# Performance work log

Hardware: AMD Instinct MI355X
Metric: run time of the kernel (lower is better)

## Reference

```python
import jax, jax.numpy as jnp
from jax import lax

D_MODEL = 2048
BATCH = 4
SEQ = 2048
DEPTH = 4

GRID_W = 64
CTX_LEN = 256
N_MIXERS = 3
EPS = 1e-6
NEG_INF = -1e30

D_FF = ((8 * D_MODEL // 3 + 255) // 256) * 256

GLA_HEADS = 4
GLA_DK = D_MODEL // 2
GLA_DV = D_MODEL
GLA_DK_HEAD = GLA_DK // GLA_HEADS
GLA_DV_HEAD = GLA_DV // GLA_HEADS
GLA_RANK = 16
GLA_TAU = 16.0
GLA_CHUNK = 64
GLA_IN = 2 * GLA_DK + 2 * GLA_DV + 2 * GLA_RANK

SWA_HEAD_DIM = 64
SWA_HEADS = D_MODEL // SWA_HEAD_DIM
SWA_KV_HEADS = 4
SWA_GROUP = SWA_HEADS // SWA_KV_HEADS
SWA_WINDOW = 128
SWA_BLOCK = 128
SWA_IN = (SWA_HEADS + 2 * SWA_KV_HEADS) * SWA_HEAD_DIM
ROPE_BASE = 10000.0

GMLP_WIDTH = D_MODEL
GMLP_CHUNK = 128
GMLP_GROUPS = 16
GMLP_GROUP_DIM = GMLP_WIDTH // GMLP_GROUPS

N_A = (DEPTH + 2) // 3
N_B = (DEPTH + 1) // 3
N_C = DEPTH // 3


F32 = jnp.float32


def rmsnorm(x, g):
    xf = x.astype(F32)
    y = xf * lax.rsqrt(jnp.mean(xf * xf, axis=-1, keepdims=True) + EPS)
    return (y * g.astype(F32)).astype(x.dtype)


def layernorm(x, g, b):
    xf = x.astype(F32)
    mu = jnp.mean(xf, axis=-1, keepdims=True)
    var = jnp.mean(jnp.square(xf - mu), axis=-1, keepdims=True)
    return ((xf - mu) * lax.rsqrt(var + EPS) * g.astype(F32) + b.astype(F32)).astype(x.dtype)


def swiglu(h, w1, w3, w2):
    return (jax.nn.silu(h @ w1) * (h @ w3)) @ w2


def axial_rope_tables(n_tokens):
    rows = n_tokens // GRID_W
    quarter = SWA_HEAD_DIM // 4
    inv_freq = ROPE_BASE ** (-jnp.arange(quarter, dtype=F32) / quarter)
    row = jnp.repeat(jnp.arange(rows), GRID_W).astype(F32)
    col = jnp.tile(jnp.arange(GRID_W), rows).astype(F32)
    ang_r = row[:, None] * inv_freq
    ang_c = col[:, None] * inv_freq
    ang = jnp.concatenate([ang_r, ang_r, ang_c, ang_c], axis=-1)
    return jnp.cos(ang), jnp.sin(ang)


def apply_axial_rope(x, cos, sin):
    half, quarter = SWA_HEAD_DIM // 2, SWA_HEAD_DIM // 4

    def rot_half(a):
        return jnp.concatenate([-a[..., quarter:], a[..., :quarter]], axis=-1)

    rot = jnp.concatenate([rot_half(x[..., :half]), rot_half(x[..., half:])], axis=-1)
    return (x * cos + rot * sin).astype(x.dtype)


def gla_chunk_scan(q, k, v, g, s0):
    B, H, T, DK = q.shape
    n = T // GLA_CHUNK

    def split(a):
        return a.reshape(B, H, n, GLA_CHUNK, a.shape[-1]).transpose(2, 0, 1, 3, 4)

    mask = jnp.tril(jnp.ones((GLA_CHUNK, GLA_CHUNK), bool))[:, :, None]

    def step(s, inp):
        qc, kc, vc, gc = inp
        b = jnp.cumsum(gc.astype(F32), axis=2)
        o_inter = jnp.einsum('bhik,bhkv->bhiv', qc * jnp.exp(b), s)
        diff = b[:, :, :, None, :] - b[:, :, None, :, :]
        decay = jnp.where(mask, jnp.exp(jnp.where(mask, diff, 0.0)), 0.0)
        att = jnp.einsum('bhik,bhjk,bhijk->bhij', qc, kc, decay)
        o_intra = jnp.einsum('bhij,bhjv->bhiv', att, vc)
        b_last = b[:, :, -1:, :]
        s_new = (jnp.exp(b_last[:, :, 0, :])[..., None] * s
                 + jnp.einsum('bhjk,bhjv->bhkv', kc * jnp.exp(b_last - b), vc))
        return s_new, o_inter + o_intra

    s_fin, o = lax.scan(step, s0, (split(q), split(k), split(v), split(g)))
    return o.transpose(1, 2, 0, 3, 4).reshape(B, H, T, v.shape[-1]), s_fin


def gla_mixer(hx, hc, w_in, wa2, ba, onorm_g, wo, need_ctx):
    B, L, _ = hx.shape
    Lc = hc.shape[1]
    h = jnp.concatenate([hc, hx], axis=1)
    T = Lc + L
    p = h @ w_in
    q, k, v, og, a_f, a_b = jnp.split(
        p, [GLA_DK, 2 * GLA_DK, 2 * GLA_DK + GLA_DV, 2 * GLA_DK + 2 * GLA_DV,
            2 * GLA_DK + 2 * GLA_DV + GLA_RANK], axis=-1)

    def heads(a):
        return a.reshape(B, T, GLA_HEADS, -1).transpose(0, 2, 1, 3)

    q = heads(q) * (GLA_DK_HEAD ** -0.5)
    k, v = heads(k), heads(v)

    def log_decay(a, d):
        return heads(jax.nn.log_sigmoid((a @ wa2[d] + ba[d]).astype(F32)) / GLA_TAU)

    g_f, g_b = log_decay(a_f, 0), log_decay(a_b, 1)
    s0 = jnp.zeros((B, GLA_HEADS, GLA_DK_HEAD, GLA_DV_HEAD), F32)
    o_f, _ = gla_chunk_scan(q, k, v, g_f, s0)

    def rev(a):
        return jnp.concatenate([jnp.flip(a[:, :, :Lc], 2), jnp.flip(a[:, :, Lc:], 2)], axis=2)

    o_b, _ = gla_chunk_scan(rev(q), rev(k), rev(v), rev(g_b), s0)
    o = o_f + rev(o_b)
    o = rmsnorm(o, onorm_g.reshape(GLA_HEADS, 1, GLA_DV_HEAD))
    o = o.transpose(0, 2, 1, 3).reshape(B, T, GLA_DV).astype(hx.dtype) * jax.nn.silu(og)
    yx = o[:, Lc:] @ wo
    yc = (o[:, :Lc] @ wo) if need_ctx else None
    return yx, yc


def sink_softmax(logits, sink):
    s = jnp.broadcast_to(sink.astype(F32).reshape(SWA_KV_HEADS, SWA_GROUP, 1, 1),
                         logits.shape[:-1] + (1,))
    return jax.nn.softmax(jnp.concatenate([s, logits], axis=-1), axis=-1)[..., 1:]


def swa_mixer(hx, hc, w_in, sink, wo, cos, sin, need_ctx):
    B, L, _ = hx.shape
    Lc = hc.shape[1]
    scale = SWA_HEAD_DIM ** -0.5
    nq, nk = SWA_HEADS * SWA_HEAD_DIM, SWA_KV_HEADS * SWA_HEAD_DIM

    def proj(h):
        p = h @ w_in
        n = h.shape[1]
        q = p[..., :nq].reshape(B, n, SWA_KV_HEADS, SWA_GROUP, SWA_HEAD_DIM)
        k = p[..., nq:nq + nk].reshape(B, n, SWA_KV_HEADS, SWA_HEAD_DIM)
        v = p[..., nq + nk:].reshape(B, n, SWA_KV_HEADS, SWA_HEAD_DIM)
        return q, k, v

    qc, kc, vc = proj(hc)
    qx, kx, vx = proj(hx)
    qx = apply_axial_rope(qx, cos[:, None, None, :], sin[:, None, None, :]) * scale
    kx = apply_axial_rope(kx, cos[:, None, :], sin[:, None, :])
    qc = qc * scale

    pad = ((0, 0), (SWA_WINDOW, SWA_WINDOW), (0, 0), (0, 0))
    kx_p, vx_p = jnp.pad(kx, pad), jnp.pad(vx, pad)
    span = SWA_BLOCK + 2 * SWA_WINDOW

    def block(j):
        start = j * SWA_BLOCK
        qb = lax.dynamic_slice_in_dim(qx, start, SWA_BLOCK, axis=1)
        kb = lax.dynamic_slice_in_dim(kx_p, start, span, axis=1)
        vb = lax.dynamic_slice_in_dim(vx_p, start, span, axis=1)
        qpos = start + jnp.arange(SWA_BLOCK)
        kpos = start - SWA_WINDOW + jnp.arange(span)
        valid = ((jnp.abs(qpos[:, None] - kpos[None, :]) <= SWA_WINDOW)
                 & (kpos[None, :] >= 0) & (kpos[None, :] < L))
        lw = jnp.where(valid, jnp.einsum('bqkgd,bskd->bkgqs', qb, kb).astype(F32), NEG_INF)
        lc = jnp.einsum('bqkgd,bskd->bkgqs', qb, kc).astype(F32)
        p = sink_softmax(jnp.concatenate([lc, lw], axis=-1), sink).astype(vb.dtype)
        return (jnp.einsum('bkgqs,bskd->bqkgd', p[..., :Lc], vc)
                + jnp.einsum('bkgqs,bskd->bqkgd', p[..., Lc:], vb))

    o = lax.map(block, jnp.arange(L // SWA_BLOCK))
    o = jnp.moveaxis(o, 0, 1).reshape(B, L, nq)
    yx = o @ wo
    yc = None
    if need_ctx:
        pc = sink_softmax(jnp.einsum('bqkgd,bskd->bkgqs', qc, kc).astype(F32), sink).astype(vc.dtype)
        oc = jnp.einsum('bkgqs,bskd->bqkgd', pc, vc).reshape(B, Lc, nq)
        yc = oc @ wo
    return yx, yc


def gmlp_mixer(h, w_in, ln_g, ln_b, ws, bs, wo):
    B, T, _ = h.shape
    p = jax.nn.gelu(h @ w_in)
    u, v = p[..., :GMLP_WIDTH], p[..., GMLP_WIDTH:]
    v = layernorm(v, ln_g, ln_b)
    vg = v.reshape(B, T // GMLP_CHUNK, GMLP_CHUNK, GMLP_GROUPS, GMLP_GROUP_DIM)
    mixed = jnp.einsum('gij,bnjgc->bnigc', ws, vg) + bs.T[None, None, :, :, None]
    return (u * mixed.reshape(B, T, GMLP_WIDTH)) @ wo


def setup_inputs(seed: int = 0) -> dict:
    key = jax.random.key(seed)
    ks = jax.random.split(key, 26)
    D, F = D_MODEL, D_FF
    nrm = jax.random.normal
    return {
        "x": nrm(ks[0], (BATCH, SEQ, D), F32),
        "c": nrm(ks[1], (BATCH, D), F32),
        "ctx": nrm(ks[2], (BATCH, CTX_LEN, D), F32),
        "c_ctx": nrm(ks[3], (D,), F32),
        "ada_w": nrm(ks[4], (DEPTH, D, 6 * D), F32) * (0.5 * D ** -0.5),
        "ada_b": nrm(ks[5], (DEPTH, 6 * D), F32) * 0.02,
        "norm_g": 1.0 + 0.05 * nrm(ks[6], (DEPTH, 4, D), F32),
        "ffn_w1": nrm(ks[7], (DEPTH, D, F), F32) * D ** -0.5,
        "ffn_w3": nrm(ks[8], (DEPTH, D, F), F32) * D ** -0.5,
        "ffn_w2": nrm(ks[9], (DEPTH, F, D), F32) * F ** -0.5,
        "gla_w_in": nrm(ks[10], (N_A, D, GLA_IN), F32) * D ** -0.5,
        "gla_wa2": nrm(ks[11], (N_A, 2, GLA_RANK, GLA_DK), F32) * GLA_RANK ** -0.5,
        "gla_ba": nrm(ks[12], (N_A, 2, GLA_DK), F32) * 0.1,
        "gla_onorm_g": 1.0 + 0.05 * nrm(ks[13], (N_A, GLA_DV), F32),
        "gla_wo": nrm(ks[14], (N_A, GLA_DV, D), F32) * GLA_DV ** -0.5,
        "attn_w_in": nrm(ks[15], (N_B, D, SWA_IN), F32) * D ** -0.5,
        "attn_sink": nrm(ks[16], (N_B, SWA_HEADS), F32) * 0.5,
        "attn_wo": nrm(ks[17], (N_B, SWA_HEADS * SWA_HEAD_DIM, D), F32) * (SWA_HEADS * SWA_HEAD_DIM) ** -0.5,
        "gmlp_w_in": nrm(ks[18], (N_C, D, 2 * GMLP_WIDTH), F32) * D ** -0.5,
        "gmlp_ln_g": 1.0 + 0.05 * nrm(ks[19], (N_C, GMLP_WIDTH), F32),
        "gmlp_ln_b": 0.02 * nrm(ks[20], (N_C, GMLP_WIDTH), F32),
        "gmlp_ws": nrm(ks[21], (N_C, GMLP_GROUPS, GMLP_CHUNK, GMLP_CHUNK), F32) * GMLP_CHUNK ** -0.5,
        "gmlp_bs": 1.0 + 0.1 * nrm(ks[22], (N_C, GMLP_GROUPS, GMLP_CHUNK), F32),
        "gmlp_wo": nrm(ks[23], (N_C, GMLP_WIDTH, D), F32) * GMLP_WIDTH ** -0.5,
    }


def reference(x, c, ctx, c_ctx, ada_w, ada_b, norm_g, ffn_w1, ffn_w3, ffn_w2,
              gla_w_in, gla_wa2, gla_ba, gla_onorm_g, gla_wo,
              attn_w_in, attn_sink, attn_wo,
              gmlp_w_in, gmlp_ln_g, gmlp_ln_b, gmlp_ws, gmlp_bs, gmlp_wo):
    L = x.shape[1]
    cos, sin = axial_rope_tables(L)
    cx = ctx
    for i in range(DEPTH):
        last = i == DEPTH - 1
        kind, slot = i % N_MIXERS, i // N_MIXERS
        mod_x = (jax.nn.silu(c) @ ada_w[i] + ada_b[i])[:, None, :]
        mod_c = (jax.nn.silu(c_ctx) @ ada_w[i] + ada_b[i])[None, None, :]
        shm, scm, gm, shf, scf, gf = jnp.split(mod_x, 6, axis=-1)
        shm_c, scm_c, gm_c, shf_c, scf_c, gf_c = jnp.split(mod_c, 6, axis=-1)

        hx = rmsnorm(x, norm_g[i, 0]) * (1.0 + scm) + shm
        hc = rmsnorm(cx, norm_g[i, 0]) * (1.0 + scm_c) + shm_c
        if kind == 0:
            yx, yc = gla_mixer(hx, hc, gla_w_in[slot], gla_wa2[slot], gla_ba[slot],
                               gla_onorm_g[slot], gla_wo[slot], not last)
        elif kind == 1:
            yx, yc = swa_mixer(hx, hc, attn_w_in[slot], attn_sink[slot], attn_wo[slot],
                               cos, sin, not last)
# ... rest of the reference not shown
```

## Files before the change

kernel.hip:

```cpp
#define MK_ONE_LAUNCH 1
#include <hip/hip_runtime.h>
#include <cstdio>
#include <cstdint>

#define LAS __attribute__((address_space(3)))
#define GAS __attribute__((address_space(1)))

namespace pg8 {
#define PG8_LAS __attribute__((address_space(3)))
typedef unsigned short bf16_t;
typedef short bf16x8 __attribute__((ext_vector_type(8)));
typedef float f32x4 __attribute__((ext_vector_type(4)));
typedef float f32x2 __attribute__((ext_vector_type(2)));
typedef unsigned u32x4 __attribute__((ext_vector_type(4)));
typedef unsigned u32x2 __attribute__((ext_vector_type(2)));
constexpr int BM = 256, BK = 64, HALF = 128, HTB = HALF * BK * 2  , STAGE_BYTES = 8 * HTB, NXCD = 8, WGM = 4;

__host__ __device__ __forceinline__ int lds_byte(int r, int c) { const int st = (r >> 4) * 2 + (c >> 5), rr = r & 15, cc = c & 31, ob = rr * 64 + cc * 2; return st * 1024 + (ob ^ (((ob >> 9) & 1) << 5)); }
__host__ __device__ __forceinline__ void stage_rc(int b, int& R, int& C) { const int st = b / 1024, sb = b % 1024, swz = sb ^ (((sb >> 9) & 1) << 5); R = (st >> 1) * 16 + swz / 64; C = (st & 1) * 32 + (swz % 64) / 2; }
__host__ __device__ __forceinline__ int perm32(int rho) { const int n = rho >> 4, i = rho & 15; return 8 * (i >> 2) + 4 * n + (i & 3); }

struct Unit { int pm, pn, k0, nt, part; };
struct Gemm { const bf16_t* A; const bf16_t* Bt; int M, N, K, ldk; };

struct Sched {
    int nM, nN, nwg, G, c, skip;
    __device__ __forceinline__ void init(int nM_, int nN_, int G_, int c_, int skip_) { nM = nM_; nN = nN_; nwg = nM * nN; G = G_; c = c_; skip = skip_; one = 0; opm = 0; opn = 0; dual = 0; se = 0; so = 0; }
    int one, opm, opn;
    int dual, se, so;
    __device__ __forceinline__ void init_one(bool valid, int pm_, int pn_) { nM = nN = nwg = G = c = skip = 0; dual = 0; se = 0; so = 0; one = valid ? 1 : -1; opm = pm_; opn = pn_; }
    __device__ __forceinline__ bool next(int i, Unit& u) const {
        u.k0 = 0; u.nt = 0; u.part = -1;
        if (one) { if (one < 0 || i > 0) return false; u.pm = opm; u.pn = opn; return true; }
        if (dual && i >= 1) { if (i > 1) return false; const int sl = c & 7; u.pm = 9 * (c >> 6); u.pn = (c >> 3) & 7; u.part = sl; u.nt = (sl & 1) ? so : se; u.k0 = 64 * ((sl >> 1) * (se + so) + (sl & 1) * se); return true; }
        const long L = (long)i * G + c; if (L >= nwg) return false;
        int wgid = (int)L; { const int q = nwg / NXCD, r = nwg % NXCD, xcd = wgid % NXCD, off = wgid / NXCD; wgid = (xcd < r ? xcd * (q + 1) : r * (q + 1) + (xcd - r) * q) + off; }
        const int nig = WGM * nN, gid = wgid / nig, fm = gid * WGM, gsz = (nM - fm) < WGM ? (nM - fm) : WGM;
        int pm = fm + ((wgid % nig) % gsz); u.pn = (wgid % nig) / gsz;
        if (skip) pm = pm + (pm >> 3) + 1;
        u.pm = pm; return true;
    }
    __device__ __forceinline__ void a_ready(const Unit&) const {}
    __device__ __forceinline__ void done(const Unit&) const {}
};

typedef __bf16 bf16x2_t __attribute__((ext_vector_type(2)));
__device__ __forceinline__ unsigned cvt_pk_bf16(float lo, float hi) { const f32x2 v = {lo, hi}; const bf16x2_t b = __builtin_convertvector(v, bf16x2_t); return __builtin_bit_cast(unsigned, b); }
__device__ __forceinline__ float silu_f(float x) { return x * __builtin_amdgcn_rcpf(1.0f + __builtin_amdgcn_exp2f(-1.44269504f * x)); }
__device__ __forceinline__ float gelu_tanh_f(float x) { const float z = 0.7978845608f * (x + 0.044715f * x * x * x); return x * __builtin_amdgcn_rcpf(1.0f + __builtin_amdgcn_exp2f(-2.88539008f * z)); }
__device__ __forceinline__ u32x4 pack8(const f32x4& a, const f32x4& b) { u32x4 w; w.x = cvt_pk_bf16(a[0], a[1]); w.y = cvt_pk_bf16(a[2], a[3]); w.z = cvt_pk_bf16(b[0], b[1]); w.w = cvt_pk_bf16(b[2], b[3]); return w; }
__device__ __forceinline__ u32x2 pack4(const f32x4& a) { u32x2 w; w.x = cvt_pk_bf16(a[0], a[1]); w.y = cvt_pk_bf16(a[2], a[3]); return w; }

struct EpiF32 {
    static constexpr bool PERM = false, AFTER_DRAIN = false;
    float* C; int ldc;
    __device__ __forceinline__ void operator()(const f32x4 (&acc)[2][2][4][2], const Unit& u, int wr, int wc, int fr, int fq) const {
        const int row0 = u.pm * BM + wr * 64 + fr, col0 = u.pn * BM + wc * 32 + 4 * fq;
#pragma unroll
        for (int ai = 0; ai < 2; ++ai)
#pragma unroll
            for (int m = 0; m < 4; ++m) { float* rowp = C + (size_t)(row0 + ai * HALF + m * 16) * ldc + col0;
#pragma unroll
                for (int bj = 0; bj < 2; ++bj)
#pragma unroll
                    for (int n = 0; n < 2; ++n) *(f32x4*)(rowp + bj * HALF + n * 16) = acc[ai][bj][m][n]; }
    }
};
struct EpiY {
    static constexpr bool PERM = true, AFTER_DRAIN = false;
    bf16_t* Y; bf16_t* P; int ldc;
    __device__ __forceinline__ void operator()(const f32x4 (&acc)[2][2][4][2], const Unit& u, int wr, int wc, int fr, int fq) const {
        const int col0 = u.pn * BM + wc * 32 + 8 * fq;
        bf16_t* base; int row0;
        if (u.part >= 0) { base = P + (size_t)u.part * 1024 * ldc; row0 = (u.pm / 9) * BM + wr * 64 + fr; } else { base = Y; row0 = u.pm * BM + wr * 64 + fr; }
#pragma unroll
        for (int ai = 0; ai < 2; ++ai)
#pragma unroll
            for (int m = 0; m < 4; ++m) { bf16_t* rowp = base + (size_t)(row0 + ai * HALF + m * 16) * ldc + col0;
#pragma unroll
                for (int bj = 0; bj < 2; ++bj) *(u32x4*)(rowp + bj * HALF) = pack8(acc[ai][bj][m][0], acc[ai][bj][m][1]); }
    }
};
struct EpiUp {
    static constexpr bool PERM = true, AFTER_DRAIN = false;
    bf16_t* H; int ldc;
    __device__ __forceinline__ void operator()(const f32x4 (&acc)[2][2][4][2], const Unit& u, int wr, int wc, int fr, int fq) const {
        const int row0 = u.pm * BM + wr * 64 + fr, col0 = u.pn * HALF + wc * 32 + 8 * fq;
#pragma unroll
        for (int ai = 0; ai < 2; ++ai)
#pragma unroll
            for (int m = 0; m < 4; ++m) { bf16_t* rowp = H + (size_t)(row0 + ai * HALF + m * 16) * ldc + col0;
                f32x4 v0, v1;
#pragma unroll
                for (int j = 0; j < 4; ++j) { v0[j] = silu_f(acc[ai][0][m][0][j]) * acc[ai][1][m][0][j]; v1[j] = silu_f(acc[ai][0][m][1][j]) * acc[ai][1][m][1][j]; }
                *(u32x4*)rowp = pack8(v0, v1); }
    }
};
struct EpiGlaIn {
    static constexpr bool PERM = true, AFTER_DRAIN = false;
    bf16_t *Q, *K, *V, *OG; float* A32;
    __device__ __forceinline__ void operator()(const f32x4 (&acc)[2][2][4][2], const Unit& u, int wr, int wc, int fr, int fq) const {
        const int row0 = u.pm * BM + wr * 64 + fr, pn = u.pn;
        if (pn == 24) {
            if (wc == 0) {
#pragma unroll
                for (int ai = 0; ai < 2; ++ai)
#pragma unroll
                    for (int m = 0; m < 4; ++m) { float* ap = A32 + (size_t)(row0 + ai * HALF + m * 16) * 32 + 8 * fq; *(f32x4*)ap = acc[ai][0][m][0]; *(f32x4*)(ap + 4) = acc[ai][0][m][1]; }
            }
            return;
        }
        bf16_t* base; int ldc, colt; float sc = 1.0f; bool act = false;
        if (pn < 4) { base = Q; ldc = 1024; colt = pn * BM; sc = 0.0625f; }
        else if (pn < 8) { base = K; ldc = 1024; colt = (pn - 4) * BM; }
        else if (pn < 16) { base = V; ldc = 2048; colt = (pn - 8) * BM; }
        else { base = OG; ldc = 2048; colt = (pn - 16) * BM; act = true; }
        const int col0 = colt + wc * 32 + 8 * fq;
#pragma unroll
        for (int ai = 0; ai < 2; ++ai)
#pragma unroll
            for (int m = 0; m < 4; ++m) { bf16_t* rowp = base + (size_t)(row0 + ai * HALF + m * 16) * ldc + col0;
#pragma unroll
                for (int bj = 0; bj < 2; ++bj) { f32x4 v0 = acc[ai][bj][m][0] * sc, v1 = acc[ai][bj][m][1] * sc;
                    if (act) {
#pragma unroll
                        for (int j = 0; j < 4; ++j) { v0[j] = silu_f(v0[j]); v1[j] = silu_f(v1[j]); } }
                    *(u32x4*)(rowp + bj * HALF) = pack8(v0, v1); } }
    }
};
struct EpiSwaIn {
    static constexpr bool PERM = false, AFTER_DRAIN = false;
    bf16_t *SQ, *SK, *SV; const float* ropeC; const float* ropeS;
    __device__ __forceinline__ void operator()(const f32x4 (&acc)[2][2][4][2], const Unit& u, int wr, int wc, int fr, int fq) const {
        const int row0 = u.pm * BM + wr * 64 + fr, pn = u.pn;
        bf16_t* base; int ldc, colt; float sc = 1.0f; const bool rope = true;
        if (pn < 8) { base = SQ; ldc = 2048; colt = pn * BM; sc = 0.125f * 1.4426950408889634f; }
        else if (pn == 8) { base = SK; ldc = 256; colt = 0; }
        else {
#pragma unroll
            for (int ai = 0; ai < 2; ++ai)
#pragma unroll
                for (int m = 0; m < 4; ++m) { const int row = row0 + ai * HALF + m * 16, b = row / 2304, t = row - b * 2304;
#pragma unroll
                    for (int bj = 0; bj < 2; ++bj)
#pragma unroll
                        for (int n = 0; n < 2; ++n) { const int c0 = bj * HALF + wc * 32 + n * 16 + 4 * fq; const u32x2 w = pack4(acc[ai][bj][m][n]);
                            bf16_t* vp = SV + ((size_t)(b * 4 + (c0 >> 6)) * 64 + (c0 & 63)) * 2304 + t;
                            vp[0] = (bf16_t)(w.x & 0xffffu); vp[2304] = (bf16_t)(w.x >> 16); vp[2 * 2304] = (bf16_t)(w.y & 0xffffu); vp[3 * 2304] = (bf16_t)(w.y >> 16); } }
            return;
        }
        const int col0 = colt + wc * 32 + 4 * fq, half = wc & 1;
#pragma unroll
        for (int ai = 0; ai < 2; ++ai)
#pragma unroll
            for (int m = 0; m < 4; ++m) { const int row = row0 + ai * HALF + m * 16, t = row % 2304; bf16_t* rowp = base + (size_t)row * ldc + col0;
                f32x4 cs = (f32x4){1.f, 1.f, 1.f, 1.f}, sn = (f32x4){0.f, 0.f, 0.f, 0.f};
                if (rope && t >= 256) { const int tl = t - 256, pos = half ? (tl & 63) : (tl >> 6); cs = *(const f32x4*)(ropeC + pos * 16 + 4 * fq); sn = *(const f32x4*)(ropeS + pos * 16 + 4 * fq); }
#pragma unroll
                for (int bj = 0; bj < 2; ++bj) { const f32x4 x0 = acc[ai][bj][m][0], x1 = acc[ai][bj][m][1];
                    const f32x4 o0 = (x0 * cs - x1 * sn) * sc, o1 = (x1 * cs + x0 * sn) * sc;
                    *(u32x2*)(rowp + bj * HALF) = pack4(o0); *(u32x2*)(rowp + bj * HALF + 16) = pack4(o1); } }
    }
};
struct EpiGmlpIn {
    static constexpr bool PERM = true, AFTER_DRAIN = false;
    bf16_t *U, *V;
    __device__ __forceinline__ void operator()(const f32x4 (&acc)[2][2][4][2], const Unit& u, int wr, int wc, int fr, int fq) const {
        const int row0 = u.pm * BM + wr * 64 + fr, pn = u.pn;
        bf16_t* base = pn < 8 ? U : V; const int col0 = (pn & 7) * BM + wc * 32 + 8 * fq;
#pragma unroll
        for (int ai = 0; ai < 2; ++ai)
#pragma unroll
            for (int m = 0; m < 4; ++m) { bf16_t* rowp = base + (size_t)(row0 + ai * HALF + m * 16) * 2048 + col0;
#pragma unroll
                for (int bj = 0; bj < 2; ++bj) { f32x4 v0, v1;
#pragma unroll
                    for (int j = 0; j < 4; ++j) { v0[j] = gelu_tanh_f(acc[ai][bj][m][0][j]); v1[j] = gelu_tanh_f(acc[ai][bj][m][1][j]); }
                    *(u32x4*)(rowp + bj * HALF) = pack8(v0, v1); } }
    }
};

template <class Epi, class Sched, bool ALIGN_EPI = false, bool SP2 = false>
__device__ __forceinline__ void gemm_phase(PG8_LAS unsigned char* lds, const Gemm g, const Sched& S, const Epi& E) {
    int tid_l = threadIdx.x; asm volatile("" : "+v"(tid_l));
    const int tid = tid_l, wid = __builtin_amdgcn_readfirstlane(tid >> 6), lane = tid & 63, wr = wid >> 2, wc = wid & 3, fr = lane & 15, fq = lane >> 4;
    const int K = g.K, nt = K / BK, LDK = g.ldk;
    unsigned voffA[2], voffB[2];
#pragma unroll
// ... 62 lines not shown
            PG8_WAIT_V(8); PG8_WAIT_L(0); PG8_BAR; PG8_MMA(0, 0, At, B0); PG8_MMA(0, 1, At, B1); PG8_BAR; PG8_SCHED;
            PG8_LDA(At, 1, 1); PG8_STAGE(PG8_SB(1, 0), b3, voffB); PG8_STAGE(PG8_SB(1, 1), b3 + hstep, voffB); PG8_STAGE(PG8_SA(1, 0), a3, voffA);
            PG8_WAIT_V(8); PG8_WAIT_L(0); PG8_BAR; PG8_MMA(1, 0, At, B0); PG8_MMA(1, 1, At, B1); PG8_BAR; PG8_SCHED;
            } else {
            PG8_LDB(B0, 0, 0); PG8_SCHED; PG8_LDA(At, 0, 0); PG8_STAGE(PG8_SA(1, 1), a1 + hstep, voffA);
            PG8_WAIT_L(8); PG8_BAR; PG8_WAIT_L(0); PG8_MMA(0, 0, At, B0); PG8_BAR; PG8_SCHED;
            PG8_LDB(B1, 0, 1); PG8_STAGE(PG8_SB(0, 0), b2, voffB);
            PG8_BAR; PG8_WAIT_L(0); PG8_MMA(0, 1, At, B1); PG8_BAR;
            PG8_LDA(At, 0, 1); PG8_STAGE(PG8_SA(0, 0), a2, voffA);
            PG8_BAR; PG8_WAIT_L(0); PG8_MMA(1, 0, At, B0); PG8_BAR; PG8_SCHED;
            PG8_STAGE(PG8_SB(0, 1), b2 + hstep, voffB);
            PG8_WAIT_V(6); PG8_BAR; PG8_MMA(1, 1, At, B1); PG8_BAR;
            PG8_LDB(B0, 1, 0); PG8_SCHED; PG8_LDA(At, 1, 0); PG8_STAGE(PG8_SA(0, 1), a2 + hstep, voffA);
            PG8_WAIT_L(8); PG8_BAR; PG8_WAIT_L(0); PG8_MMA(0, 0, At, B0); PG8_BAR; PG8_SCHED;
            PG8_LDB(B1, 1, 1); PG8_STAGE(PG8_SB(1, 0), b3, voffB);
            PG8_BAR; PG8_WAIT_L(0); PG8_MMA(0, 1, At, B1); PG8_BAR;
            PG8_LDA(At, 1, 1); PG8_STAGE(PG8_SA(1, 0), a3, voffA);
            PG8_BAR; PG8_WAIT_L(0); PG8_MMA(1, 0, At, B0); PG8_BAR; PG8_SCHED;
            PG8_STAGE(PG8_SB(1, 1), b3 + hstep, voffB);
            PG8_WAIT_V(6); PG8_BAR; PG8_MMA(1, 1, At, B1); PG8_BAR;
            }
        }
        if constexpr (ALIGN_EPI) { if (wr == 0) PG8_BAR; }
        if constexpr (!Epi::AFTER_DRAIN) { E(acc, cur, wr, wc, fr, fq); S.done(cur); }
        if (!has_next) break;
#pragma unroll
        for (int a = 0; a < 2; ++a)
#pragma unroll
            for (int b = 0; b < 2; ++b)
#pragma unroll
                for (int m = 0; m < 4; ++m)
#pragma unroll
                    for (int n = 0; n < 2; ++n) acc[a][b][m][n] = (f32x4){0.f, 0.f, 0.f, 0.f};
        cur = nxt; cA = nA; cB = nB; ++ui;
        if constexpr (ALIGN_EPI) { if (wr == 1) PG8_BAR; }
    }
    PG8_WAIT_V(0);
    if constexpr (!ALIGN_EPI) { if (wr == 0) PG8_BAR; }
    PG8_BAR;
    if constexpr (Epi::AFTER_DRAIN) { E.fused(acc, cur, wr, wc, fr, fq, lds, wid, lane); S.done(cur); }
#undef PG8_SA
#undef PG8_SB
#undef PG8_STAGE
#undef PG8_LDA
#undef PG8_LDB
#undef PG8_MMA
#undef PG8_WAIT_V
// ... 20 lines not shown
constexpr size_t MiB = 1u << 20;
constexpr size_t WS_CTL = 0, CTL_ZERO_BYTES = 1 * MiB;
constexpr size_t WS_MOD = 1 * MiB;
constexpr size_t WS_ROPE = 2 * MiB;
constexpr size_t WS_STAT = 3 * MiB;
constexpr size_t WS_A32 = 4 * MiB;
constexpr size_t WS_W = 8 * MiB;
constexpr size_t WS_FFNW = WS_W, FFNW_STRIDE = 66 * MiB, FFNW_W2 = 44 * MiB;
constexpr size_t WS_GLAW = WS_W + 264 * MiB, GLAW_STRIDE = 33 * MiB, GLAW_WO = 25 * MiB;
constexpr size_t WS_SWAW = WS_GLAW + 66 * MiB, SWAW_WO = 10 * MiB;
constexpr size_t WS_GMW = WS_SWAW + 18 * MiB, GMW_WO = 16 * MiB;
constexpr size_t WS_X = 384 * MiB;
constexpr size_t WS_Y = 456 * MiB;
constexpr size_t WS_HA = 528 * MiB;
constexpr size_t WS_HFF = 564 * MiB;
constexpr size_t WS_MIX = 664 * MiB;
constexpr size_t MIX_GQ = 0, MIX_GK = 18 * MiB, MIX_GV = 36 * MiB, MIX_GOG = 72 * MiB, MIX_GOF = 108 * MiB, MIX_GOB = 144 * MiB;
constexpr size_t MIX_GQT = 180 * MiB, MIX_GKT = 216 * MiB, MIX_GVT = 252 * MiB, MIX_GATT = 288 * MiB, MIX_GDEC = 298 * MiB;
constexpr size_t MIX_SQ = 0, MIX_SK = 36 * MiB, MIX_SV = 41 * MiB;
constexpr size_t MIX_U = 0, MIX_V = 36 * MiB;
constexpr size_t WS_YP = 968 * MiB;
constexpr size_t WS_END = 1000 * MiB;
static_assert(WS_GMW + 24 * MiB <= WS_X && WS_HFF + (size_t)M * FF * 2 <= WS_MIX, "d_ws map");
constexpr int CW_BAR = 4096;

constexpr int RING_BYTES = 131072, LDS_BYTES = 163840, LDSCTL_OFF = LDS_BYTES - 1024, MISC_OFF = LDSCTL_OFF + 320;

#define LDS_WAIT() asm volatile("s_waitcnt lgkmcnt(0)" ::: "memory")
#define VM_WAIT() asm volatile("s_waitcnt vmcnt(0)" ::: "memory")
__device__ __forceinline__ unsigned pk2(float lo, float hi) { return pg8::cvt_pk_bf16(lo, hi); }
__device__ __forceinline__ unsigned f2bf(float f) { return pg8::cvt_pk_bf16(f, 0.f) & 0xffffu; }
__device__ __forceinline__ float bf2f(unsigned short b) { return __builtin_bit_cast(float, (unsigned)b << 16); }
__device__ __forceinline__ float bflo(unsigned u) { return __builtin_bit_cast(float, u << 16); }
__device__ __forceinline__ float bfhi(unsigned u) { return __builtin_bit_cast(float, u & 0xffff0000u); }
__device__ __forceinline__ float wave_sum(float v) {
#pragma unroll
    for (int o = 1; o < 64; o <<= 1) v += __shfl_xor(v, o);
    return v;
}
__device__ __forceinline__ float wave_max(float v) {
#pragma unroll
    for (int o = 1; o < 64; o <<= 1) v = fmaxf(v, __shfl_xor(v, o));
    return v;
}

#define XB_TMO      128
// ... 226 lines not shown
        for (int r = r0; r < r0 + nr; ++r) {
            const int b = r / TT, t = r - b * TT, mi = t < LC ? 4 : b;
            if (mi != cur) { cur = mi; const float* mod = MOD + (size_t)mi * (6 * D); f32x4 g[8], sc[8];
                load_row8(ng, lane, g); load_row8(mod + D, lane, sc); load_row8(mod, lane, cC);
#pragma unroll
                for (int j = 0; j < 8; ++j) cB[j] = g[j] * (1.0f + sc[j]); }
            f32x4 x[8]; load_row8(input_row(OPQF(a.in[0]), OPQF(a.in[2]), r), lane, x);
            const float rs = 1.0f / sqrtf(wave_sum(sumsq8(x)) * (1.0f / D) + EPS);
#pragma unroll
            for (int j = 0; j < 8; ++j) x[j] = x[j] * rs * cB[j] + cC[j];
            store_h8(HA + (size_t)r * D, lane, x);
        }
    }
}
__device__ __forceinline__ void load_xrow(const float* fin, const bf16* Xb, bool from_input, int lane, f32x4 (&x)[8]) {
    if (from_input) load_row8(fin, lane, x);
    else {
#pragma unroll
        for (int j = 0; j < 8; ++j) { const u32x2 w = *(const GAS u32x2*)(Xb + (64 * j + lane) * 4); x[j] = (f32x4){bflo(w.x), bfhi(w.x), bflo(w.y), bfhi(w.y)}; } }
}
template <int WHICH> __device__ __forceinline__ void resid_phase(const Args& a, int l, LAS unsigned char* lds, int tid, int wave, int lane, int wg, int G) {
    const float* MOD = (const float*)(OPQ(a.ws) + WS_MOD); const float* ng = OPQF(a.in[6]);
    bf16* X = (bf16*)(OPQ(a.ws) + WS_X); const bf16* Y = (const bf16*)(OPQ(a.ws) + WS_Y); bf16* HA = (bf16*)(OPQ(a.ws) + WS_HA);
    const bf16* YP = (const bf16*)(OPQ(a.ws) + WS_YP); const float* xin = OPQF(a.in[0]); const float* cin = OPQF(a.in[2]);
    const bool last = (l == DEPTH - 1), final_out = last && WHICH == 1, from_input = (l == 0 && WHICH == 0);
    LAS float* PAR = (LAS float*)lds;
    for (int rb = wg; rb < 256; rb += G) {
        const int bb = (rb * 36) / TT;
        __syncthreads();
#pragma unroll
        for (int slot = 0; slot < 2; ++slot) { const int mi = slot ? bb : 4; const float* mod = MOD + (size_t)(l * 5 + mi) * (6 * D);
            const f32x4 gt = *(const GAS f32x4*)(mod + (WHICH ? 5 : 2) * D + 4 * tid), gy = *(const GAS f32x4*)(ng + (size_t)(l * 4 + (WHICH ? 3 : 1)) * D + 4 * tid);
            *(LAS f32x4*)(PAR + (slot * 3 + 0) * D + 4 * tid) = gt * gy;
            if (!final_out) { const float* gn = WHICH ? ng + (size_t)((l + 1) * 4) * D : ng + (size_t)(l * 4 + 2) * D;
                const float* modn = WHICH ? MOD + (size_t)((l + 1) * 5 + mi) * (6 * D) : mod;
                const f32x4 g = *(const GAS f32x4*)(gn + 4 * tid), sc = *(const GAS f32x4*)(modn + (WHICH ? 1 : 4) * D + 4 * tid), sh = *(const GAS f32x4*)(modn + (WHICH ? 0 : 3) * D + 4 * tid);
                *(LAS f32x4*)(PAR + (slot * 3 + 1) * D + 4 * tid) = g * (1.0f + sc); *(LAS f32x4*)(PAR + (slot * 3 + 2) * D + 4 * tid) = sh; } }
        __syncthreads();
        int r0, nr; wave_rows(rb, wave, r0, nr);
        f32x4 x[8], xn[8]; u32x2 yb[8], ybn[8];
        { const int r = r0; const int b = r / TT, t = r - b * TT;
          load_xrow(from_input ? input_row(xin, cin, r) : nullptr, X + (size_t)r * D, from_input, lane, x);
          if (t >= LC) {
#pragma unroll
              for (int j = 0; j < 8; ++j) yb[j] = *(const GAS u32x2*)(Y + (size_t)r * D + (64 * j + lane) * 4); } }
#pragma unroll 1
        for (int r = r0; r < r0 + nr; ++r) {
            const int b = r / TT, t = r - b * TT;
            if (r + 1 < r0 + nr) { const int rn = r + 1, bn = rn / TT, tn = rn - bn * TT;
                load_xrow(from_input ? input_row(xin, cin, rn) : nullptr, X + (size_t)rn * D, from_input, lane, xn);
                if (tn >= LC) {
#pragma unroll
                    for (int j = 0; j < 8; ++j) ybn[j] = *(const GAS u32x2*)(Y + (size_t)rn * D + (64 * j + lane) * 4); } }
            if (!(last && t < LC)) {
            const LAS float* par = PAR + (t < LC ? 0 : 3 * D);
            f32x4 y[8];
            if (t < LC) { const bf16* yp = YP + (size_t)(b * LC + t) * D;
#pragma unroll
                for (int j = 0; j < 8; ++j) y[j] = (f32x4){0.f, 0.f, 0.f, 0.f};
#pragma unroll
                for (int sl = 0; sl < 8; ++sl) {
#pragma unroll
                    for (int j = 0; j < 8; ++j) { const u32x2 w = *(const GAS u32x2*)(yp + (size_t)sl * (NB * LC) * D + (64 * j + lane) * 4); y[j] += (f32x4){bflo(w.x), bfhi(w.x), bflo(w.y), bfhi(w.y)}; } } }
            else {
#pragma unroll
                for (int j = 0; j < 8; ++j) y[j] = (f32x4){bflo(yb[j].x), bfhi(yb[j].x), bflo(yb[j].y), bfhi(yb[j].y)}; }
            const float rs = 1.0f / sqrtf(wave_sum(sumsq8(y)) * (1.0f / D) + EPS);
#pragma unroll
            for (int j = 0; j < 8; ++j) x[j] = x[j] + *(const LAS f32x4*)(par + (64 * j + lane) * 4) * (y[j] * rs);
            if (final_out) { float* xd = a.out + ((size_t)b * SEQ + (t - LC)) * D;
#pragma unroll
                for (int j = 0; j < 8; ++j) *(GAS f32x4*)(xd + (64 * j + lane) * 4) = x[j]; }
            else {
                store_h8(X + (size_t)r * D, lane, x);
                const float rs2 = 1.0f / sqrtf(wave_sum(sumsq8(x)) * (1.0f / D) + EPS);
#pragma unroll
                for (int j = 0; j < 8; ++j) x[j] = x[j] * rs2 * *(const LAS f32x4*)(par + D + (64 * j + lane) * 4) + *(const LAS f32x4*)(par + 2 * D + (64 * j + lane) * 4);
                store_h8(HA + (size_t)r * D, lane, x);
            }
            }
#pragma unroll
            for (int j = 0; j < 8; ++j) { x[j] = xn[j]; yb[j] = ybn[j]; }
        }
    }
}

// ... 478 lines not shown
                pg8::EpiGmlpIn E{(pg8::bf16_t*)(OPQ(args.ws) + WS_MIX + MIX_U), (pg8::bf16_t*)(OPQ(args.ws) + WS_MIX + MIX_V)};
                if (SITE(2)) pg8::gemm_phase<pg8::EpiGmlpIn, pg8::Sched, true, true>(lds, g, S, E);
            }
            { const int nun = 36 * (kind == 0 ? GLA_NP / 256 : (kind == 1 ? SWA_N / 256 : GM_N / 256)); if (LIGHT(nun)) { const int li = wg - (nun % G); if (!last && li < 64) { FRESH_TID(); adaln_unit(args, lds, tid, wave, lane, l + 1, li); } PULL(tr_need(base + 6 + REACH), Q_IN); } }
            } SEAM(base + 0);
        }
        if (IN(base + 1)) { FRESH_TID(); REPS(base + 1) {
            if (kind == 0) gla_prep_phase(args, slot, lds, tid, wave, lane, wg, G);
            else if (kind == 1) swa_attn_phase(args, last, lds, tid, wave, lane, wg, G);
            else gmlp_stats_phase(args, last, lane, gw, ngw);
            __syncthreads(); } SEAM(base + 1);
        }
        if (IN(base + 2) && kind != 1) { FRESH_TID(); REPS(base + 2) {
            if (kind == 0) gla_scan_phase(args, lds, tid, wave, lane, wg, G);
            else gmlp_spatial_phase(args, last, lds, tid, wave, lane, wg, G);
            __syncthreads(); } SEAM(base + 2);
        }
        if (IN(base + 3) && kind == 0) { FRESH_TID(); REPS(base + 3) {
            gla_onorm_phase(args, slot, last, lane, gw, ngw);
            __syncthreads(); } SEAM(base + 3);
        }
        if (IN(base + 4)) { REPS(base + 4) {
            const size_t wo = kind == 0 ? WS_GLAW + slot * GLAW_STRIDE + GLAW_WO : (kind == 1 ? WS_SWAW + SWAW_WO : WS_GMW + GMW_WO);
            { pg8::Gemm g{HA, (const pg8::bf16_t*)(OPQ(args.ws) + wo), M, D, D, D}; pg8::Sched S; S.init(32, D / 256, G, wg, 1); if (!last) { S.dual = 1; S.se = 4; S.so = 4; }
              pg8::EpiY E{(pg8::bf16_t*)(OPQ(args.ws) + WS_Y), (pg8::bf16_t*)(OPQ(args.ws) + WS_YP), D};
              if (SITE(3)) pg8::gemm_phase<pg8::EpiY, pg8::Sched, true, true>(lds, g, S, E); }
            } SEAM(base + 4);
        }
        if (IN(base + 5)) { FRESH_TID(); if (SITE(7)) resid_phase<0>(args, l, lds, tid, wave, lane, wg, G); PULL(tr_need(base + 6), 1 << 20); SEAM(base + 5); }
        if (IN(base + 6)) { REPS(base + 6) {
            pg8::Gemm g{HA, (const pg8::bf16_t*)(OPQ(args.ws) + WS_FFNW + l * FFNW_STRIDE), M, 2 * FF, D, D}; pg8::Sched S; S.init(last ? 32 : 36, 2 * FF / 256, G, wg, last ? 1 : 0);
            pg8::EpiUp E{(pg8::bf16_t*)(OPQ(args.ws) + WS_HFF), FF};
            if (SITE(4)) pg8::gemm_phase<pg8::EpiUp, pg8::Sched, true, true>(lds, g, S, E);
            PULL(tr_need(base + 7), 1 << 20);
            } SEAM(base + 6);
        }
        if (IN(base + 7)) { REPS(base + 7) {
            { pg8::Gemm g{(const pg8::bf16_t*)(OPQ(args.ws) + WS_HFF), (const pg8::bf16_t*)(OPQ(args.ws) + WS_FFNW + l * FFNW_STRIDE + FFNW_W2), M, D, FF, FF}; pg8::Sched S; S.init(32, D / 256, G, wg, 1);
              if (!last) { S.dual = 1; S.se = 12; S.so = 10; }
              pg8::EpiY E{(pg8::bf16_t*)(OPQ(args.ws) + WS_Y), (pg8::bf16_t*)(OPQ(args.ws) + WS_YP), D};
              if (SITE(5)) pg8::gemm_phase<pg8::EpiY, pg8::Sched, true, true>(lds, g, S, E); }
            } SEAM(base + 7);
        }
        if (IN(base + 8)) { FRESH_TID(); if (SITE(7)) resid_phase<1>(args, l, lds, tid, wave, lane, wg, G); if (!last) PULL(tr_need(base + 9), 1 << 20); SEAM(base + 8); }
    }
#undef IN
#undef SEAM
}

#ifndef MK_ONE_LAUNCH
#define MK_ONE_LAUNCH 0
#endif
extern "C" void kernel_launch(void* const* d_in, const int* in_sizes, int n_in, void* d_out, int out_size, void* d_ws, size_t ws_size, hipStream_t stream) {
    static int grid = 0;
    if (grid == 0) {
        if (n_in != 24 || out_size != NB * SEQ * D || ws_size < WS_END) { fprintf(stderr, "kernel_launch: unexpected problem (n_in %d, out %d, ws %zu); nothing launched\n", n_in, out_size, ws_size); grid = -1; return; }
        int dev = 0, cus = 0, per_cu = 0;
        if (hipGetDevice(&dev) != hipSuccess || hipDeviceGetAttribute(&cus, hipDeviceAttributeMultiprocessorCount, dev) != hipSuccess) { grid = -1; return; }
        if (hipFuncSetAttribute((const void*)trunk_fwd, hipFuncAttributeMaxDynamicSharedMemorySize, LDS_BYTES) != hipSuccess) { fprintf(stderr, "kernel_launch: hipFuncSetAttribute failed\n"); grid = -1; return; }
        if (hipOccupancyMaxActiveBlocksPerMultiprocessor(&per_cu, (const void*)trunk_fwd, NTHREADS, LDS_BYTES) != hipSuccess || per_cu < 1) { fprintf(stderr, "kernel_launch: occupancy query says %d\n", per_cu); }
        (void)hipGetLastError();
        grid = cus;
    }
    if (grid < 0) return;
// ... 19 lines not shown
```

Baseline: 4.624 ms.

## Add stream-K style split-K tail for FFN up-projection and rework context split-K passes

Adds a tail scheduler that splits leftover tiles of the SwiGLU up-projection GEMM across several workgroups along K. Partial sums go through a bf16 workspace and an atomic counter, and the last arriving workgroup reduces them before the epilogue. The context-token split-K for the Wo and down-projection GEMMs is replaced by a separate second pass into 4 f32 partial slices instead of 8 bf16 ones. Idle workgroups prefetch later weights during that pass. The aim is to cut tail-wave imbalance, at the cost of extra partial traffic, atomics and a serialized second pass.

```diff
diff --git a/kernel.hip b/kernel.hip
--- a/kernel.hip
+++ b/kernel.hip
@@ -20,20 +20,23 @@
 __host__ __device__ __forceinline__ void stage_rc(int b, int& R, int& C) { const int st = b / 1024, sb = b % 1024, swz = sb ^ (((sb >> 9) & 1) << 5); R = (st >> 1) * 16 + swz / 64; C = (st & 1) * 32 + (swz % 64) / 2; }
 __host__ __device__ __forceinline__ int perm32(int rho) { const int n = rho >> 4, i = rho & 15; return 8 * (i >> 2) + 4 * n + (i & 3); }
 
-struct Unit { int pm, pn, k0, nt, part; };
+struct Unit { int pm, pn, k0, nt, part, tile; };
 struct Gemm { const bf16_t* A; const bf16_t* Bt; int M, N, K, ldk; };
 
 struct Sched {
     int nM, nN, nwg, G, c, skip;
-    __device__ __forceinline__ void init(int nM_, int nN_, int G_, int c_, int skip_) { nM = nM_; nN = nN_; nwg = nM * nN; G = G_; c = c_; skip = skip_; one = 0; opm = 0; opn = 0; dual = 0; se = 0; so = 0; }
+    __device__ __forceinline__ void init(int nM_, int nN_, int G_, int c_, int skip_) { nM = nM_; nN = nN_; nwg = nM * nN; G = G_; c = c_; skip = skip_; one = 0; opm = 0; opn = 0; tail = 0; R = 0; Ssh = 0; Lt = 0; ktn = 0; }
     int one, opm, opn;
-    int dual, se, so;
-    __device__ __forceinline__ void init_one(bool valid, int pm_, int pn_) { nM = nN = nwg = G = c = skip = 0; dual = 0; se = 0; so = 0; one = valid ? 1 : -1; opm = pm_; opn = pn_; }
+    int tail, R, Ssh, Lt, ktn;
+    __device__ __forceinline__ void set_tail(int nt_total) { R = nwg / G; Lt = nwg - R * G; tail = 0; Ssh = 0; ktn = 0;
+        if (Lt > 0) { const int q = G / Lt; Ssh = q >= 4 ? 2 : (q >= 2 ? 1 : 0); if (Ssh > 0 && ((nt_total >> Ssh) & 1) == 0 && ((nt_total >> Ssh) << Ssh) == nt_total) { tail = 1; ktn = nt_total >> Ssh; } } }
+    __device__ __forceinline__ void init_one(bool valid, int pm_, int pn_) { nM = nN = nwg = G = c = skip = 0; tail = 0; R = 0; Ssh = 0; Lt = 0; ktn = 0; one = valid ? 1 : -1; opm = pm_; opn = pn_; }
     __device__ __forceinline__ bool next(int i, Unit& u) const {
-        u.k0 = 0; u.nt = 0; u.part = -1;
+        u.k0 = 0; u.nt = 0; u.part = -1; u.tile = 0;
         if (one) { if (one < 0 || i > 0) return false; u.pm = opm; u.pn = opn; return true; }
-        if (dual && i >= 1) { if (i > 1) return false; const int sl = c & 7; u.pm = 9 * (c >> 6); u.pn = (c >> 3) & 7; u.part = sl; u.nt = (sl & 1) ? so : se; u.k0 = 64 * ((sl >> 1) * (se + so) + (sl & 1) * se); return true; }
-        const long L = (long)i * G + c; if (L >= nwg) return false;
+        long L = (long)i * G + c;
+        if (tail && i >= R) { if (i > R || c >= (Lt << Ssh)) return false; u.tile = c >> Ssh; u.part = c & ((1 << Ssh) - 1); u.nt = ktn; u.k0 = u.part * ktn * BK; L = (long)R * G + u.tile; }
+        if (L >= nwg) return false;
         int wgid = (int)L; { const int q = nwg / NXCD, r = nwg % NXCD, xcd = wgid % NXCD, off = wgid / NXCD; wgid = (xcd < r ? xcd * (q + 1) : r * (q + 1) + (xcd - r) * q) + off; }
         const int nig = WGM * nN, gid = wgid / nig, fm = gid * WGM, gsz = (nM - fm) < WGM ? (nM - fm) : WGM;
         int pm = fm + ((wgid % nig) % gsz); u.pn = (wgid % nig) / gsz;
@@ -52,7 +55,7 @@
 __device__ __forceinline__ u32x2 pack4(const f32x4& a) { u32x2 w; w.x = cvt_pk_bf16(a[0], a[1]); w.y = cvt_pk_bf16(a[2], a[3]); return w; }
 
 struct EpiF32 {
-    static constexpr bool PERM = false, AFTER_DRAIN = false;
+    static constexpr bool PERM = false, AFTER_DRAIN = false, SPLITK = false;
     float* C; int ldc;
     __device__ __forceinline__ void operator()(const f32x4 (&acc)[2][2][4][2], const Unit& u, int wr, int wc, int fr, int fq) const {
         const int row0 = u.pm * BM + wr * 64 + fr, col0 = u.pn * BM + wc * 32 + 4 * fq;
@@ -67,23 +70,77 @@
     }
 };
 struct EpiY {
-    static constexpr bool PERM = true, AFTER_DRAIN = false;
-    bf16_t* Y; bf16_t* P; int ldc;
+    static constexpr bool PERM = true, AFTER_DRAIN = false, SPLITK = false;
+    bf16_t* Y; float* P; int ldc;
     __device__ __forceinline__ void operator()(const f32x4 (&acc)[2][2][4][2], const Unit& u, int wr, int wc, int fr, int fq) const {
-        const int col0 = u.pn * BM + wc * 32 + 8 * fq;
-        bf16_t* base; int row0;
-        if (u.part >= 0) { base = P + (size_t)u.part * 1024 * ldc; row0 = (u.pm / 9) * BM + wr * 64 + fr; } else { base = Y; row0 = u.pm * BM + wr * 64 + fr; }
-#pragma unroll
-        for (int ai = 0; ai < 2; ++ai)
-#pragma unroll
-            for (int m = 0; m < 4; ++m) { bf16_t* rowp = base + (size_t)(row0 + ai * HALF + m * 16) * ldc + col0;
-#pragma unroll
-                for (int bj = 0; bj < 2; ++bj) *(u32x4*)(rowp + bj * HALF) = pack8(acc[ai][bj][m][0], acc[ai][bj][m][1]); }
+        const int row0 = u.pm * BM + wr * 64 + fr, col0 = u.pn * BM + wc * 32 + 8 * fq;
+        if (P) {
+#pragma unroll
+            for (int ai = 0; ai < 2; ++ai)
+#pragma unroll
+                for (int m = 0; m < 4; ++m) { float* rowp = P + (ptrdiff_t)(row0 + ai * HALF + m * 16) * ldc + col0;
+#pragma unroll
+                    for (int bj = 0; bj < 2; ++bj) { *(f32x4*)(rowp + bj * HALF) = acc[ai][bj][m][0]; *(f32x4*)(rowp + bj * HALF + 4) = acc[ai][bj][m][1]; } }
+        } else {
+#pragma unroll
+            for (int ai = 0; ai < 2; ++ai)
+#pragma unroll
+                for (int m = 0; m < 4; ++m) { bf16_t* rowp = Y + (size_t)(row0 + ai * HALF + m * 16) * ldc + col0;
+#pragma unroll
+                    for (int bj = 0; bj < 2; ++bj) *(u32x4*)(rowp + bj * HALF) = pack8(acc[ai][bj][m][0], acc[ai][bj][m][1]); }
+        }
     }
 };
 struct EpiUp {
-    static constexpr bool PERM = true, AFTER_DRAIN = false;
+    static constexpr bool PERM = true, AFTER_DRAIN = false, SPLITK = true;
     bf16_t* H; int ldc;
+    unsigned* cnt; unsigned char* P; PG8_LAS unsigned* flag; int S;
+    __device__ __forceinline__ bool combine(f32x4 (&acc)[2][2][4][2], const Unit& u, int tid) const {
+        const __amdgpu_buffer_rsrc_t rs = __builtin_amdgcn_make_buffer_rsrc(P, 0, 32 << 20, 0x00020000);
+        const unsigned tile0 = (unsigned)(u.tile * S) * (16u * 8192u), lane_off = (unsigned)tid * 16u;
+        { const unsigned off = tile0 + (unsigned)u.part * (16u * 8192u) + lane_off;
+#pragma unroll
+          for (int ai = 0; ai < 2; ++ai)
+#pragma unroll
+              for (int bj = 0; bj < 2; ++bj)
+#pragma unroll
+                  for (int m = 0; m < 4; ++m) __builtin_amdgcn_raw_buffer_store_b128(pack8(acc[ai][bj][m][0], acc[ai][bj][m][1]), rs, (int)(off + (unsigned)((ai * 2 + bj) * 4 + m) * 8192u), 0, 16); }
+        asm volatile("s_waitcnt vmcnt(0)" ::: "memory");
+        __builtin_amdgcn_s_barrier();
+        if (tid == 0) {
+            const unsigned old = __hip_atomic_fetch_add(cnt + u.tile, 1u, __ATOMIC_RELAXED, __HIP_MEMORY_SCOPE_AGENT);
+            const unsigned lastw = (old == (unsigned)(S - 1)) ? 1u : 0u;
+            if (lastw) { __builtin_amdgcn_fence(__ATOMIC_ACQUIRE, "agent"); asm volatile("s_waitcnt vmcnt(0)" ::: "memory"); }
+            *(volatile PG8_LAS unsigned*)flag = lastw;
+            asm volatile("s_waitcnt lgkmcnt(0)" ::: "memory");
+        }
+        __builtin_amdgcn_s_barrier();
+        asm volatile("" ::: "memory");
+        const unsigned lastw = *(volatile PG8_LAS unsigned*)flag;
+        if (!__builtin_amdgcn_readfirstlane(lastw)) return false;
+#pragma unroll
+        for (int ai = 0; ai < 2; ++ai)
+#pragma unroll
+            for (int bj = 0; bj < 2; ++bj)
+#pragma unroll
+                for (int m = 0; m < 4; ++m) { acc[ai][bj][m][0] = (f32x4){0.f, 0.f, 0.f, 0.f}; acc[ai][bj][m][1] = (f32x4){0.f, 0.f, 0.f, 0.f}; }
+        const unsigned char* pb = P + tile0 + lane_off;
+#pragma unroll 1
+        for (int sl = 0; sl < S; ++sl) {
+#pragma unroll
+            for (int ai = 0; ai < 2; ++ai) {
+                u32x4 w[8];
+#pragma unroll
+                for (int q = 0; q < 8; ++q) w[q] = *(const GAS u32x4*)(pb + (size_t)(ai * 8 + q) * 8192);
+#pragma unroll
+                for (int q = 0; q < 8; ++q) { const int bj = q >> 2, m = q & 3;
+                    acc[ai][bj][m][0] += (f32x4){__builtin_bit_cast(float, w[q].x << 16), __builtin_bit_cast(float, w[q].x & 0xffff0000u), __builtin_bit_cast(float, w[q].y << 16), __builtin_bit_cast(float, w[q].y & 0xffff0000u)};
+                    acc[ai][bj][m][1] += (f32x4){__builtin_bit_cast(float, w[q].z << 16), __builtin_bit_cast(float, w[q].z & 0xffff0000u), __builtin_bit_cast(float, w[q].w << 16), __builtin_bit_cast(float, w[q].w & 0xffff0000u)}; }
+            }
+            pb += 16 * 8192;
+        }
+        return true;
+    }
     __device__ __forceinline__ void operator()(const f32x4 (&acc)[2][2][4][2], const Unit& u, int wr, int wc, int fr, int fq) const {
         const int row0 = u.pm * BM + wr * 64 + fr, col0 = u.pn * HALF + wc * 32 + 8 * fq;
 #pragma unroll
@@ -97,7 +154,7 @@
     }
 };
 struct EpiGlaIn {
-    static constexpr bool PERM = true, AFTER_DRAIN = false;
+    static constexpr bool PERM = true, AFTER_DRAIN = false, SPLITK = false;
     bf16_t *Q, *K, *V, *OG; float* A32;
     __device__ __forceinline__ void operator()(const f32x4 (&acc)[2][2][4][2], const Unit& u, int wr, int wc, int fr, int fq) const {
         const int row0 = u.pm * BM + wr * 64 + fr, pn = u.pn;
@@ -129,7 +186,7 @@
     }
 };
 struct EpiSwaIn {
-    static constexpr bool PERM = false, AFTER_DRAIN = false;
+    static constexpr bool PERM = false, AFTER_DRAIN = false, SPLITK = false;
     bf16_t *SQ, *SK, *SV; const float* ropeC; const float* ropeS;
     __device__ __forceinline__ void operator()(const f32x4 (&acc)[2][2][4][2], const Unit& u, int wr, int wc, int fr, int fq) const {
         const int row0 = u.pm * BM + wr * 64 + fr, pn = u.pn;
@@ -163,7 +220,7 @@
     }
 };
 struct EpiGmlpIn {
-    static constexpr bool PERM = true, AFTER_DRAIN = false;
+    static constexpr bool PERM = true, AFTER_DRAIN = false, SPLITK = false;
     bf16_t *U, *V;
     __device__ __forceinline__ void operator()(const f32x4 (&acc)[2][2][4][2], const Unit& u, int wr, int wc, int fr, int fq) const {
         const int row0 = u.pm * BM + wr * 64 + fr, pn = u.pn;
@@ -272,7 +329,9 @@
             }
         }
         if constexpr (ALIGN_EPI) { if (wr == 0) PG8_BAR; }
-        if constexpr (!Epi::AFTER_DRAIN) { E(acc, cur, wr, wc, fr, fq); S.done(cur); }
+        bool do_epi = true;
+        if constexpr (Epi::SPLITK) { if (cur.part >= 0) do_epi = E.combine(acc, cur, tid); }
+        if constexpr (!Epi::AFTER_DRAIN) { if (do_epi) E(acc, cur, wr, wc, fr, fq); S.done(cur); }
         if (!has_next) break;
 #pragma unroll
         for (int a = 0; a < 2; ++a)
@@ -339,6 +398,7 @@
 constexpr size_t WS_YP = 968 * MiB;
 constexpr size_t WS_END = 1000 * MiB;
 static_assert(WS_GMW + 24 * MiB <= WS_X && WS_HFF + (size_t)M * FF * 2 <= WS_MIX, "d_ws map");
+constexpr int CW_SPLIT = 16384;
 constexpr int CW_BAR = 4096;
 
 constexpr int RING_BYTES = 131072, LDS_BYTES = 163840, LDSCTL_OFF = LDS_BYTES - 1024, MISC_OFF = LDSCTL_OFF + 320;
@@ -611,7 +671,7 @@
 template <int WHICH> __device__ __forceinline__ void resid_phase(const Args& a, int l, LAS unsigned char* lds, int tid, int wave, int lane, int wg, int G) {
     const float* MOD = (const float*)(OPQ(a.ws) + WS_MOD); const float* ng = OPQF(a.in[6]);
     bf16* X = (bf16*)(OPQ(a.ws) + WS_X); const bf16* Y = (const bf16*)(OPQ(a.ws) + WS_Y); bf16* HA = (bf16*)(OPQ(a.ws) + WS_HA);
-    const bf16* YP = (const bf16*)(OPQ(a.ws) + WS_YP); const float* xin = OPQF(a.in[0]); const float* cin = OPQF(a.in[2]);
+    const float* YP = (const float*)(OPQ(a.ws) + WS_YP); const float* xin = OPQF(a.in[0]); const float* cin = OPQF(a.in[2]);
     const bool last = (l == DEPTH - 1), final_out = last && WHICH == 1, from_input = (l == 0 && WHICH == 0);
     LAS float* PAR = (LAS float*)lds;
     for (int rb = wg; rb < 256; rb += G) {
@@ -644,13 +704,11 @@
             if (!(last && t < LC)) {
             const LAS float* par = PAR + (t < LC ? 0 : 3 * D);
             f32x4 y[8];
-            if (t < LC) { const bf16* yp = YP + (size_t)(b * LC + t) * D;
-#pragma unroll
-                for (int j = 0; j < 8; ++j) y[j] = (f32x4){0.f, 0.f, 0.f, 0.f};
-#pragma unroll
-                for (int sl = 0; sl < 8; ++sl) {
-#pragma unroll
-                    for (int j = 0; j < 8; ++j) { const u32x2 w = *(const GAS u32x2*)(yp + (size_t)sl * (NB * LC) * D + (64 * j + lane) * 4); y[j] += (f32x4){bflo(w.x), bfhi(w.x), bflo(w.y), bfhi(w.y)}; } } }
+            if (t < LC) { const float* yp = YP + (size_t)(b * LC + t) * D; load_row8(yp, lane, y);
+#pragma unroll
+                for (int sl = 1; sl < 4; ++sl) { f32x4 pp[8]; load_row8(yp + (size_t)sl * (NB * LC) * D, lane, pp);
+#pragma unroll
+                    for (int j = 0; j < 8; ++j) y[j] += pp[j]; } }
             else {
 #pragma unroll
                 for (int j = 0; j < 8; ++j) y[j] = (f32x4){bflo(yb[j].x), bfhi(yb[j].x), bflo(yb[j].y), bfhi(yb[j].y)}; }
@@ -1175,24 +1233,35 @@
         }
         if (IN(base + 4)) { REPS(base + 4) {
             const size_t wo = kind == 0 ? WS_GLAW + slot * GLAW_STRIDE + GLAW_WO : (kind == 1 ? WS_SWAW + SWAW_WO : WS_GMW + GMW_WO);
-            { pg8::Gemm g{HA, (const pg8::bf16_t*)(OPQ(args.ws) + wo), M, D, D, D}; pg8::Sched S; S.init(32, D / 256, G, wg, 1); if (!last) { S.dual = 1; S.se = 4; S.so = 4; }
-              pg8::EpiY E{(pg8::bf16_t*)(OPQ(args.ws) + WS_Y), (pg8::bf16_t*)(OPQ(args.ws) + WS_YP), D};
-              if (SITE(3)) pg8::gemm_phase<pg8::EpiY, pg8::Sched, true, true>(lds, g, S, E); }
+#pragma unroll 1
+            for (int pass = 0; pass < (last ? 1 : 2); ++pass) {
+                pg8::Gemm g{HA, (const pg8::bf16_t*)(OPQ(args.ws) + wo), M, D, D, D}; pg8::Sched S; S.init(32, D / 256, G, wg, 1);
+                pg8::EpiY E{(pg8::bf16_t*)(OPQ(args.ws) + WS_Y), nullptr, D};
+                if (pass) { const int cp = wg >> 5, sl = wg & 3, Ks = D / 4; g.A += sl * Ks; g.Bt += sl * Ks; g.K = Ks; S.init_one(wg < 128, 9 * cp, (wg >> 2) & 7);
+                    E.P = (float*)(OPQ(args.ws) + WS_YP) + (ptrdiff_t)sl * (NB * LC) * D + (ptrdiff_t)(cp - 9 * cp) * 256 * D; }
+                if (SITE(3)) pg8::gemm_phase<pg8::EpiY, pg8::Sched, true, true>(lds, g, S, E);
+            }
+            if (!last && wg >= 128) PULL(tr_need(base + 6 + REACH), Q_WO);
             } SEAM(base + 4);
         }
         if (IN(base + 5)) { FRESH_TID(); if (SITE(7)) resid_phase<0>(args, l, lds, tid, wave, lane, wg, G); PULL(tr_need(base + 6), 1 << 20); SEAM(base + 5); }
         if (IN(base + 6)) { REPS(base + 6) {
-            pg8::Gemm g{HA, (const pg8::bf16_t*)(OPQ(args.ws) + WS_FFNW + l * FFNW_STRIDE), M, 2 * FF, D, D}; pg8::Sched S; S.init(last ? 32 : 36, 2 * FF / 256, G, wg, last ? 1 : 0);
-            pg8::EpiUp E{(pg8::bf16_t*)(OPQ(args.ws) + WS_HFF), FF};
+            pg8::Gemm g{HA, (const pg8::bf16_t*)(OPQ(args.ws) + WS_FFNW + l * FFNW_STRIDE), M, 2 * FF, D, D}; pg8::Sched S; S.init(last ? 32 : 36, 2 * FF / 256, G, wg, last ? 1 : 0); S.set_tail(D / 64);
+            pg8::EpiUp E{(pg8::bf16_t*)(OPQ(args.ws) + WS_HFF), FF, (unsigned*)(OPQ(args.ws) + WS_CTL) + CW_SPLIT + l * 128, OPQ(args.ws) + WS_YP, (LAS unsigned*)(lds + MISC_OFF + 4), 1 << S.Ssh};
             if (SITE(4)) pg8::gemm_phase<pg8::EpiUp, pg8::Sched, true, true>(lds, g, S, E);
             PULL(tr_need(base + 7), 1 << 20);
             } SEAM(base + 6);
         }
         if (IN(base + 7)) { REPS(base + 7) {
-            { pg8::Gemm g{(const pg8::bf16_t*)(OPQ(args.ws) + WS_HFF), (const pg8::bf16_t*)(OPQ(args.ws) + WS_FFNW + l * FFNW_STRIDE + FFNW_W2), M, D, FF, FF}; pg8::Sched S; S.init(32, D / 256, G, wg, 1);
-              if (!last) { S.dual = 1; S.se = 12; S.so = 10; }
-              pg8::EpiY E{(pg8::bf16_t*)(OPQ(args.ws) + WS_Y), (pg8::bf16_t*)(OPQ(args.ws) + WS_YP), D};
-              if (SITE(5)) pg8::gemm_phase<pg8::EpiY, pg8::Sched, true, true>(lds, g, S, E); }
+#pragma unroll 1
+            for (int pass = 0; pass < (last ? 1 : 2); ++pass) {
+                pg8::Gemm g{(const pg8::bf16_t*)(OPQ(args.ws) + WS_HFF), (const pg8::bf16_t*)(OPQ(args.ws) + WS_FFNW + l * FFNW_STRIDE + FFNW_W2), M, D, FF, FF}; pg8::Sched S; S.init(32, D / 256, G, wg, 1);
+                pg8::EpiY E{(pg8::bf16_t*)(OPQ(args.ws) + WS_Y), nullptr, D};
+                if (pass) { const int cp = wg >> 5, sl = wg & 3, Ks = FF / 4; g.A += sl * Ks; g.Bt += sl * Ks; g.K = Ks; S.init_one(wg < 128, 9 * cp, (wg >> 2) & 7);
+                    E.P = (float*)(OPQ(args.ws) + WS_YP) + (ptrdiff_t)sl * (NB * LC) * D + (ptrdiff_t)(cp - 9 * cp) * 256 * D; }
+                if (SITE(5)) pg8::gemm_phase<pg8::EpiY, pg8::Sched, true, true>(lds, g, S, E);
+            }
+            if (!last && wg >= 128) PULL(tr_need(base + 9), Q_DN);
             } SEAM(base + 7);
         }
         if (IN(base + 8)) { FRESH_TID(); if (SITE(7)) resid_phase<1>(args, l, lds, tid, wave, lane, wg, G); if (!last) PULL(tr_need(base + 9), 1 << 20); SEAM(base + 8); }
```

After: 4.193 ms (median of 3 runs). 1.1x faster.
